# Performance work log

Measured on AMD Instinct MI355X. Metric: run time of the kernel, lower is better.

The kernel has to match this reference:

```python
"""One inference step (DEPTH layers) of a hybrid decoder trunk with Hymba-style parallel head groups.

Each layer: RMSNorm -> ONE combined input projection whose columns are split between
  group A: HGRN2 gated linear recurrence with state expansion (8 heads, key dim 128, value dim 128)
  group B: Conformer convolution module (GLU -> causal depthwise conv width 31 -> per-token
           group norm over channel groups -> swish)
-> concat over groups -> ONE output projection (which also acts as the Conformer's final
pointwise projection) -> residual; RMSNorm -> SwiGLU FFN -> residual. One final RMSNorm.
16 learned meta tokens are prepended to prompt sequences and dropped from y_prompt.

Inputs:
  x_prompt   (BATCH, SEQ, D_MODEL)
  x_sample   (DEC_BATCH, DEC_SEQ, D_MODEL)
  state_hgrn (DEPTH, DEC_BATCH, A_HEADS, A_DK, A_DV)   recurrent matrix state of group A
  state_conv (DEPTH, DEC_BATCH, CONV_W-1, B_WIDTH)     last 30 depthwise-conv input rows of group B
  + weights.
Outputs (tuple):
  y_prompt              (BATCH, SEQ, D_MODEL)
  y_sample              (DEC_BATCH, DEC_SEQ, D_MODEL)
  new_state_hgrn_prompt (DEPTH, BATCH, A_HEADS, A_DK, A_DV)
  new_state_conv_prompt (DEPTH, BATCH, CONV_W-1, B_WIDTH)
  new_state_hgrn_sample (DEPTH, DEC_BATCH, A_HEADS, A_DK, A_DV)
  new_state_conv_sample (DEPTH, DEC_BATCH, CONV_W-1, B_WIDTH)
"""
import jax, jax.numpy as jnp
from jax import lax

D_MODEL = 2048
BATCH = 4
SEQ = 2048
DEPTH = 1
DEC_BATCH = 128
DEC_SEQ = 1

N_META = 16
MIX_WIDTH = D_MODEL
A_WIDTH = MIX_WIDTH // 2
B_WIDTH = MIX_WIDTH - A_WIDTH
A_EXPAND = 128
A_HEADS = A_WIDTH // A_EXPAND
A_DK = A_EXPAND
A_DV = A_WIDTH // A_HEADS
CHUNK = 64
CONV_W = 31
B_GROUPS = 8
D_FF = -(-8 * D_MODEL // (3 * 256)) * 256
IN_COLS = 4 * A_WIDTH + 2 * B_WIDTH
EPS = 1e-6


def _rmsnorm(x, g):
    xf = x.astype(jnp.float32)
    y = xf * lax.rsqrt(jnp.mean(xf * xf, axis=-1, keepdims=True) + EPS)
    return (y * g.astype(jnp.float32)).astype(x.dtype)


def _gla_chunk(S0, q, k, v, logf):
    """Exact causal gated linear recurrence over one chunk.
    S_t = diag(f_t) S_{t-1} + k_t v_t^T,  o_t = S_t^T q_t.
    q,k,logf: (B,H,C,dk)  v: (B,H,C,dv)  S0: (B,H,dk,dv)"""
    C = q.shape[2]
    b = jnp.cumsum(logf, axis=2)
    mask = jnp.tril(jnp.ones((C, C), dtype=bool))[None, None, :, :, None]
    diff = b[:, :, :, None, :] - b[:, :, None, :, :]
    decay = jnp.exp(jnp.where(mask, diff, -jnp.inf))
    scores = jnp.einsum('bhtk,bhsk,bhtsk->bhts', q, k, decay)
    o = jnp.einsum('bhts,bhsv->bhtv', scores, v) + \
        jnp.einsum('bhtk,bhkv->bhtv', q * jnp.exp(b), S0)
    b_last = b[:, :, -1, :]
    S_new = jnp.exp(b_last)[..., None] * S0 + \
        jnp.einsum('bhsk,bhsv->bhkv', k * jnp.exp(b_last[:, :, None, :] - b), v)
    return o, S_new


def _hgrn_prompt(q, k, v, logf):
    """Prompt sequences: meta tokens form their own leading chunk, real tokens follow in CHUNK blocks."""
    B, H, T, _ = q.shape
    S0 = jnp.zeros((B, H, A_DK, A_DV), jnp.float32)
    o_meta, S = _gla_chunk(S0, q[:, :, :N_META], k[:, :, :N_META], v[:, :, :N_META], logf[:, :, :N_META])
    n_chunks = (T - N_META) // CHUNK

    def to_chunks(t):
        t = t[:, :, N_META:]
        return t.reshape(B, H, n_chunks, CHUNK, t.shape[-1]).transpose(2, 0, 1, 3, 4)

    def step(S_c, xs):
        qc, kc, vc, fc = xs
        o_c, S_n = _gla_chunk(S_c, qc, kc, vc, fc)
        return S_n, o_c

    S, o_rest = lax.scan(step, S, (to_chunks(q), to_chunks(k), to_chunks(v), to_chunks(logf)))
    o_rest = o_rest.transpose(1, 2, 0, 3, 4).reshape(B, H, n_chunks * CHUNK, A_DV)
    return jnp.concatenate([o_meta, o_rest], axis=2), S


def _layer(h, conv_buf, S0, is_prompt, lb, g_mix, w_in, hgrn_g, conv_w, conv_b, gn_g, gn_b,
           w_out, g_ffn, w_gate, w_up, w_down):
    B, T, _ = h.shape
    f32 = jnp.float32
    z = _rmsnorm(h, g_mix) @ w_in
    q, f, i, og, ga, gb = jnp.split(
        z, [A_WIDTH, 2 * A_WIDTH, 3 * A_WIDTH, 4 * A_WIDTH, 4 * A_WIDTH + B_WIDTH], axis=-1)

    def heads(t, d):
        return t.reshape(B, T, A_HEADS, d).transpose(0, 2, 1, 3).astype(f32)

    fgate = lb + (1.0 - lb) * jax.nn.sigmoid(f.astype(f32))
    qh = jax.nn.silu(heads(q, A_DK))
    kh = heads(1.0 - fgate, A_DK)
    logf = heads(jnp.log(fgate), A_DK)
    vh = heads(i, A_DV)
    if is_prompt:
        o, S_new = _hgrn_prompt(qh, kh, vh, logf)
    else:
        o, S_new = _gla_chunk(S0.astype(f32), qh, kh, vh, logf)
    o = o.transpose(0, 2, 1, 3)
    o = o * lax.rsqrt(jnp.mean(o * o, axis=-1, keepdims=True) + EPS) * hgrn_g.astype(f32).reshape(A_HEADS, A_DV)
    o_a = o.reshape(B, T, A_WIDTH) * jax.nn.silu(og.astype(f32))

    u = ga.astype(f32) * jax.nn.sigmoid(gb.astype(f32))
    ucat = jnp.concatenate([conv_buf.astype(f32), u], axis=1)
    c = lax.conv_general_dilated(ucat, conv_w.astype(f32)[:, None, :], window_strides=(1,),
                                 padding='VALID', dimension_numbers=('NWC', 'WIO', 'NWC'),
                                 feature_group_count=B_WIDTH) + conv_b.astype(f32)
    new_buf = ucat[:, -(CONV_W - 1):]
    cg = c.reshape(B, T, B_GROUPS, B_WIDTH // B_GROUPS)
    mu = jnp.mean(cg, axis=-1, keepdims=True)
    var = jnp.mean(jnp.square(cg - mu), axis=-1, keepdims=True)
    cn = ((cg - mu) * lax.rsqrt(var + EPS)).reshape(B, T, B_WIDTH) * gn_g.astype(f32) + gn_b.astype(f32)
    o_b = jax.nn.silu(cn)

    h = h + jnp.concatenate([o_a, o_b], axis=-1).astype(h.dtype) @ w_out

    hf = _rmsnorm(h, g_ffn)
    h = h + (jax.nn.silu(hf @ w_gate) * (hf @ w_up)) @ w_down
    return h, S_new, new_buf


def setup_inputs(seed: int = 0) -> dict:
    key = jax.random.key(seed)
    ks = jax.random.split(key, 20)
    n = jax.random.normal
    return {
        "x_prompt": n(ks[0], (BATCH, SEQ, D_MODEL), jnp.float32),
        "x_sample": n(ks[1], (DEC_BATCH, DEC_SEQ, D_MODEL), jnp.float32),
        "state_hgrn": 0.3 * n(ks[2], (DEPTH, DEC_BATCH, A_HEADS, A_DK, A_DV), jnp.float32),
        "state_conv": n(ks[3], (DEPTH, DEC_BATCH, CONV_W - 1, B_WIDTH), jnp.float32),
        "meta_tokens": n(ks[4], (N_META, D_MODEL), jnp.float32),
        "norm_mix_g": 1.0 + 0.02 * n(ks[5], (DEPTH, D_MODEL), jnp.float32),
        "w_in": n(ks[6], (DEPTH, D_MODEL, IN_COLS), jnp.float32) * D_MODEL ** -0.5,
        "lb_logits": 0.5 * n(ks[7], (DEPTH + 1, A_WIDTH), jnp.float32),
        "hgrn_norm_g": 1.0 + 0.02 * n(ks[8], (DEPTH, A_WIDTH), jnp.float32),
        "conv_w": n(ks[9], (DEPTH, CONV_W, B_WIDTH), jnp.float32) * CONV_W ** -0.5,
        "conv_b": 0.02 * n(ks[10], (DEPTH, B_WIDTH), jnp.float32),
        "gn_g": 1.0 + 0.02 * n(ks[11], (DEPTH, B_WIDTH), jnp.float32),
        "gn_b": 0.02 * n(ks[12], (DEPTH, B_WIDTH), jnp.float32),
        "w_out": n(ks[13], (DEPTH, MIX_WIDTH, D_MODEL), jnp.float32) * MIX_WIDTH ** -0.5,
        "norm_ffn_g": 1.0 + 0.02 * n(ks[14], (DEPTH, D_MODEL), jnp.float32),
        "w_ffn_gate": n(ks[15], (DEPTH, D_MODEL, D_FF), jnp.float32) * D_MODEL ** -0.5,
        "w_ffn_up": n(ks[16], (DEPTH, D_MODEL, D_FF), jnp.float32) * D_MODEL ** -0.5,
        "w_ffn_down": n(ks[17], (DEPTH, D_FF, D_MODEL), jnp.float32) * D_FF ** -0.5,
        "norm_final_g": 1.0 + 0.02 * n(ks[18], (D_MODEL,), jnp.float32),
    }


def reference(x_prompt, x_sample, state_hgrn, state_conv, meta_tokens, norm_mix_g, w_in, lb_logits,
              hgrn_norm_g, conv_w, conv_b, gn_g, gn_b, w_out, norm_ffn_g, w_ffn_gate, w_ffn_up,
              w_ffn_down, norm_final_g):
    lb_all = jnp.cumsum(jax.nn.softmax(lb_logits.astype(jnp.float32), axis=0), axis=0)

    hp = jnp.concatenate(
        [jnp.broadcast_to(meta_tokens.astype(x_prompt.dtype)[None], (x_prompt.shape[0], N_META, D_MODEL)), x_prompt],
        axis=1)
    hs = x_sample
    zero_buf = jnp.zeros((x_prompt.shape[0], CONV_W - 1, B_WIDTH), jnp.float32)

    sp_list, cp_list, ss_list, cs_list = [], [], [], []
    for l in range(DEPTH):
        p = (lb_all[l], norm_mix_g[l], w_in[l], hgrn_norm_g[l], conv_w[l], conv_b[l], gn_g[l], gn_b[l],
             w_out[l], norm_ffn_g[l], w_ffn_gate[l], w_ffn_up[l], w_ffn_down[l])
        hp, S_p, buf_p = _layer(hp, zero_buf, None, True, *p)
        hs, S_s, buf_s = _layer(hs, state_conv[l], state_hgrn[l], False, *p)
        sp_list.append(S_p.astype(x_prompt.dtype))
        cp_list.append(buf_p.astype(x_prompt.dtype))
        ss_list.append(S_s.astype(x_sample.dtype))
        cs_list.append(buf_s.astype(x_sample.dtype))

    y_prompt = _rmsnorm(hp, norm_final_g)[:, N_META:]
    y_sample = _rmsnorm(hs, norm_final_g)
    new_state_hgrn_prompt = jnp.stack(sp_list)
    new_state_conv_prompt = jnp.stack(cp_list)
    new_state_hgrn_sample = jnp.stack(ss_list)
    new_state_conv_sample = jnp.stack(cs_list)
    return (y_prompt, y_sample, new_state_hgrn_prompt, new_state_conv_prompt, new_state_hgrn_sample, new_state_conv_sample)
```

## Files before the change

### kernel.hip

```cpp
#include <hip/hip_runtime.h>
#include <hip/hip_cooperative_groups.h>
#include <cstdio>
#include <cstdint>
namespace cg = cooperative_groups;
namespace pg8 {
#define PG8_LAS __attribute__((address_space(3)))
typedef unsigned short bf16_t;
typedef short bf16x8 __attribute__((ext_vector_type(8)));
typedef float f32x4 __attribute__((ext_vector_type(4)));
typedef unsigned u32x4 __attribute__((ext_vector_type(4)));
constexpr int BM = 256, BK = 64, HALF = 128, HTB = HALF * BK * 2  , STAGE_BYTES = 8 * HTB, NXCD = 8, WGM = 8;

__host__ __device__ __forceinline__ int lds_byte(int r, int c) { const int st = (r >> 4) * 2 + (c >> 5), rr = r & 15, cc = c & 31, ob = rr * 64 + cc * 2; return st * 1024 + (ob ^ (((ob >> 9) & 1) << 5)); }
__host__ __device__ __forceinline__ void stage_rc(int b, int& R, int& C) { const int st = b / 1024, sb = b % 1024, swz = sb ^ (((sb >> 9) & 1) << 5); R = (st >> 1) * 16 + swz / 64; C = (st & 1) * 32 + (swz % 64) / 2; }
__host__ __device__ __forceinline__ int perm32(int rho) { const int n = rho >> 4, i = rho & 15; return 8 * (i >> 2) + 4 * n + (i & 3); }

struct Unit { int pm, pn; };
struct Gemm { const bf16_t* A; const bf16_t* Bt; int M, N, K; };

struct StaticOrder {
    int nM, nN, nwg, G, c;
    __host__ __device__ void init(int M, int N, int G_, int c_) { nM = M / BM; nN = N / BM; nwg = nM * nN; G = G_; c = c_; }
    __host__ __device__ bool next(int i, Unit& u) const {
        const long L = (long)i * G + c; if (L >= nwg) return false;
        int wgid = (int)L; { const int q = nwg / NXCD, r = nwg % NXCD, xcd = wgid % NXCD, off = wgid / NXCD; wgid = (xcd < r ? xcd * (q + 1) : r * (q + 1) + (xcd - r) * q) + off; }
        const int nig = WGM * nN, gid = wgid / nig, fm = gid * WGM, gsz = (nM - fm) < WGM ? (nM - fm) : WGM;
        u.pm = fm + ((wgid % nig) % gsz); u.pn = (wgid % nig) / gsz; return true;
    }
    __device__ __forceinline__ void a_ready(const Unit&) const {}
    __device__ __forceinline__ void done(const Unit&) const {}
};
__device__ __forceinline__ unsigned cvt_pk_bf16(float lo, float hi) { unsigned r; asm volatile("v_cvt_pk_bf16_f32 %0, %1, %2" : "=v"(r) : "v"(lo), "v"(hi)); return r; }
template <class Epi, class Sched, bool ALIGN_EPI = false, bool SP2 = false>
__device__ __forceinline__ void gemm_phase(PG8_LAS unsigned char* lds, const Gemm g, const Sched& S, const Epi& E) {
    const int tid = threadIdx.x, wid = __builtin_amdgcn_readfirstlane(tid >> 6), lane = tid & 63, wr = wid >> 2, wc = wid & 3, fr = lane & 15, fq = lane >> 4;
    const int K = g.K, nt = K / BK;
    unsigned voffA[2], voffB[2];
#pragma unroll
    for (int i = 0; i < 2; ++i) { int R, C; stage_rc(tid * 16 + i * 8192, R, C); const int Rb = Epi::PERM ? ((R & ~31) + perm32(R & 31)) : R;
        voffA[i] = (unsigned)(R * K + C) * 2u; voffB[i] = (unsigned)(Rb * K + C) * 2u; }
    const size_t kstep = (size_t)(BK * 2);
    const size_t hstep = (size_t)HALF * K * 2;
    const size_t tstep = 2 * hstep;
    const unsigned ldsw = (unsigned)wid * 1024u;
    const int aoff = lds_byte(wr * 64 + fr, fq * 8), boff = lds_byte(wc * 32 + fr, fq * 8);
#define PG8_SA(b, h) (((b) * 2 + (h)) * HTB)
#define PG8_SB(b, h) ((4 + (b) * 2 + (h)) * HTB)
#define PG8_STAGE(bufoff, gbase, voff) do { _Pragma("unroll") for (int _i = 0; _i < 2; ++_i) \
        __builtin_amdgcn_global_load_lds((const unsigned*)((const char*)(gbase) + (voff)[_i]), (PG8_LAS unsigned*)(lds + (bufoff) + ldsw + _i * 8192), 16, 0, 0); } while (0)
#define PG8_LDA(dst, b, h) do { _Pragma("unroll") for (int m = 0; m < 4; ++m) _Pragma("unroll") for (int k = 0; k < 2; ++k) dst[m][k] = *(const PG8_LAS bf16x8*)(lds + PG8_SA(b, h) + aoff + m * 2048 + k * 1024); } while (0)
#define PG8_LDB(dst, b, h) do { _Pragma("unroll") for (int n = 0; n < 2; ++n) _Pragma("unroll") for (int k = 0; k < 2; ++k) dst[n][k] = *(const PG8_LAS bf16x8*)(lds + PG8_SB(b, h) + boff + n * 2048 + k * 1024); } while (0)
#define PG8_MMA(ai, bj, At, Bt) do { __builtin_amdgcn_s_setprio(1); _Pragma("unroll") for (int m = 0; m < 4; ++m) _Pragma("unroll") for (int n = 0; n < 2; ++n) _Pragma("unroll") for (int k = 0; k < 2; ++k) \
        acc[ai][bj][m][n] = __builtin_amdgcn_mfma_f32_16x16x32_bf16(Bt[n][k], At[m][k], acc[ai][bj][m][n], 0, 0, 0); __builtin_amdgcn_s_setprio(0); } while (0)
#define PG8_WAIT_V(n) asm volatile("s_waitcnt vmcnt(" #n ")" ::: "memory")
#define PG8_WAIT_L(n) asm volatile("s_waitcnt lgkmcnt(" #n ")" ::: "memory")
#define PG8_BAR __builtin_amdgcn_s_barrier()
#define PG8_SCHED __builtin_amdgcn_sched_barrier(0)
    Unit cur, nxt; int ui = 0;
    if (!S.next(0, cur)) return;
    f32x4 acc[2][2][4][2];
#pragma unroll
    for (int a = 0; a < 2; ++a)
#pragma unroll
        for (int b = 0; b < 2; ++b)
#pragma unroll
            for (int m = 0; m < 4; ++m)
#pragma unroll
                for (int n = 0; n < 2; ++n) acc[a][b][m][n] = (f32x4){0.f, 0.f, 0.f, 0.f};
    bf16x8 At[4][2], B0[2][2], B1[2][2];
    const char* cA = (const char*)g.A + (size_t)cur.pm * tstep; const char* cB = (const char*)g.Bt + (size_t)cur.pn * tstep;
    S.a_ready(cur);
    if constexpr (SP2) {
        PG8_STAGE(PG8_SB(0, 0), cB, voffB); PG8_STAGE(PG8_SB(0, 1), cB + hstep, voffB); PG8_STAGE(PG8_SA(0, 0), cA, voffA); PG8_STAGE(PG8_SA(0, 1), cA + hstep, voffA);
        if (wr == 1) PG8_BAR;
        PG8_WAIT_V(2); PG8_BAR;
        PG8_STAGE(PG8_SB(1, 0), cB + kstep, voffB); PG8_STAGE(PG8_SA(1, 0), cA + kstep, voffA); PG8_STAGE(PG8_SB(1, 1), cB + hstep + kstep, voffB);
        PG8_WAIT_V(6); PG8_BAR;
    } else {
        PG8_STAGE(PG8_SB(0, 0), cB, voffB); PG8_STAGE(PG8_SA(0, 0), cA, voffA); PG8_STAGE(PG8_SB(0, 1), cB + hstep, voffB); PG8_STAGE(PG8_SA(0, 1), cA + hstep, voffA);
        if (wr == 1) PG8_BAR;
        PG8_WAIT_V(4); PG8_BAR;
        PG8_STAGE(PG8_SB(1, 0), cB + kstep, voffB); PG8_STAGE(PG8_SA(1, 0), cA + kstep, voffA); PG8_STAGE(PG8_SB(1, 1), cB + hstep + kstep, voffB);
        PG8_WAIT_V(6); PG8_BAR;
    }
    for (;;) {
        const bool has_next = S.next(ui + 1, nxt);
        const char* nA = has_next ? (const char*)g.A + (size_t)nxt.pm * tstep : cA; const char* nB = has_next ? (const char*)g.Bt + (size_t)nxt.pn * tstep : cB;
        for (int t = 0; t < nt; t += 2) {
            const bool last = (t == nt - 2);
            const char* a1 = cA + (size_t)(t + 1) * kstep;
            const char* a2 = last ? nA : cA + (size_t)(t + 2) * kstep; const char* b2 = last ? nB : cB + (size_t)(t + 2) * kstep;
            const char* a3 = a2 + kstep; const char* b3 = b2 + kstep;
            if (last && has_next) S.a_ready(nxt);
            if constexpr (SP2) {
            PG8_LDB(B0, 0, 0); PG8_LDB(B1, 0, 1); PG8_SCHED; PG8_LDA(At, 0, 0); PG8_STAGE(PG8_SA(1, 1), a1 + hstep, voffA);
            PG8_WAIT_V(8); PG8_WAIT_L(0); PG8_BAR; PG8_MMA(0, 0, At, B0); PG8_MMA(0, 1, At, B1); PG8_BAR; PG8_SCHED;
            PG8_LDA(At, 0, 1); PG8_STAGE(PG8_SB(0, 0), b2, voffB); PG8_STAGE(PG8_SB(0, 1), b2 + hstep, voffB); PG8_STAGE(PG8_SA(0, 0), a2, voffA);
            PG8_WAIT_V(8); PG8_WAIT_L(0); PG8_BAR; PG8_MMA(1, 0, At, B0); PG8_MMA(1, 1, At, B1); PG8_BAR; PG8_SCHED;
            PG8_LDB(B0, 1, 0); PG8_LDB(B1, 1, 1); PG8_SCHED; PG8_LDA(At, 1, 0); PG8_STAGE(PG8_SA(0, 1), a2 + hstep, voffA);
            PG8_WAIT_V(8); PG8_WAIT_L(0); PG8_BAR; PG8_MMA(0, 0, At, B0); PG8_MMA(0, 1, At, B1); PG8_BAR; PG8_SCHED;
            PG8_LDA(At, 1, 1); PG8_STAGE(PG8_SB(1, 0), b3, voffB); PG8_STAGE(PG8_SB(1, 1), b3 + hstep, voffB); PG8_STAGE(PG8_SA(1, 0), a3, voffA);
            PG8_WAIT_V(8); PG8_WAIT_L(0); PG8_BAR; PG8_MMA(1, 0, At, B0); PG8_MMA(1, 1, At, B1); PG8_BAR; PG8_SCHED;
            } else {
            PG8_LDB(B0, 0, 0); PG8_SCHED; PG8_LDA(At, 0, 0); PG8_STAGE(PG8_SA(1, 1), a1 + hstep, voffA);
            PG8_WAIT_L(8); PG8_BAR; PG8_WAIT_L(0); PG8_MMA(0, 0, At, B0); PG8_BAR; PG8_SCHED;
            PG8_LDB(B1, 0, 1); PG8_STAGE(PG8_SB(0, 0), b2, voffB);
            PG8_BAR; PG8_WAIT_L(0); PG8_MMA(0, 1, At, B1); PG8_BAR;
            PG8_LDA(At, 0, 1); PG8_STAGE(PG8_SA(0, 0), a2, voffA);
            PG8_BAR; PG8_WAIT_L(0); PG8_MMA(1, 0, At, B0); PG8_BAR; PG8_SCHED;
            PG8_STAGE(PG8_SB(0, 1), b2 + hstep, voffB);
            PG8_WAIT_V(6); PG8_BAR; PG8_MMA(1, 1, At, B1); PG8_BAR;
            PG8_LDB(B0, 1, 0); PG8_SCHED; PG8_LDA(At, 1, 0); PG8_STAGE(PG8_SA(0, 1), a2 + hstep, voffA);
            PG8_WAIT_L(8); PG8_BAR; PG8_WAIT_L(0); PG8_MMA(0, 0, At, B0); PG8_BAR; PG8_SCHED;
            PG8_LDB(B1, 1, 1); PG8_STAGE(PG8_SB(1, 0), b3, voffB);
            PG8_BAR; PG8_WAIT_L(0); PG8_MMA(0, 1, At, B1); PG8_BAR;
            PG8_LDA(At, 1, 1); PG8_STAGE(PG8_SA(1, 0), a3, voffA);
            PG8_BAR; PG8_WAIT_L(0); PG8_MMA(1, 0, At, B0); PG8_BAR; PG8_SCHED;
            PG8_STAGE(PG8_SB(1, 1), b3 + hstep, voffB);
            PG8_WAIT_V(6); PG8_BAR; PG8_MMA(1, 1, At, B1); PG8_BAR;
            }
        }
        if constexpr (ALIGN_EPI) { if (wr == 0) PG8_BAR; }
        if constexpr (!Epi::AFTER_DRAIN) { E(acc, cur, wr, wc, fr, fq); S.done(cur); }
        if (!has_next) break;
#pragma unroll
        for (int a = 0; a < 2; ++a)
#pragma unroll
            for (int b = 0; b < 2; ++b)
#pragma unroll
                for (int m = 0; m < 4; ++m)
#pragma unroll
                    for (int n = 0; n < 2; ++n) acc[a][b][m][n] = (f32x4){0.f, 0.f, 0.f, 0.f};
        cur = nxt; cA = nA; cB = nB; ++ui;
        if constexpr (ALIGN_EPI) { if (wr == 1) PG8_BAR; }
    }
    PG8_WAIT_V(0);
    if constexpr (!ALIGN_EPI) { if (wr == 0) PG8_BAR; }
    PG8_BAR;
    if constexpr (Epi::AFTER_DRAIN) { E.fused(acc, cur, wr, wc, fr, fq, lds, wid, lane); S.done(cur); }
#undef PG8_SA
#undef PG8_SB
#undef PG8_STAGE
#undef PG8_LDA
#undef PG8_LDB
#undef PG8_MMA
#undef PG8_WAIT_V
#undef PG8_WAIT_L
#undef PG8_BAR
#undef PG8_SCHED
}
}

constexpr int D = 2048, NB = 4, SEQ = 2048, NMETA = 16, TP = SEQ + NMETA, MPROMPT = NB * TP, NS = 128, MREAL = MPROMPT + NS, MP = 8448;
constexpr int AW = 1024, NH = 8, NCHUNK = 33, CW = 31, FF = 5632, NIN = 6144, NITEM = NB * NH * NCHUNK;
constexpr float EPS = 1e-6f;
static_assert(MP % 256 == 0 && MP >= MREAL, "row padding");

constexpr size_t MiB = 1u << 20;
constexpr size_t WS_CTL = 0;
constexpr size_t WS_WIN = 1 * MiB, WS_WOUT = 25 * MiB, WS_WGU = 33 * MiB, WS_WD = 77 * MiB;
constexpr size_t WS_XN = 99 * MiB;
constexpr size_t WS_A2 = 132 * MiB;
constexpr size_t WS_QS = 165 * MiB, WS_V = WS_QS + 16896 * 1024, WS_G = WS_V + 16896 * 1024, WS_U = WS_G + 16896 * 1024;
constexpr size_t WS_LF = 231 * MiB;
constexpr size_t WS_SB = 264 * MiB;
constexpr size_t WS_AC = 297 * MiB;
constexpr size_t WS_A4 = 165 * MiB;
constexpr size_t WS_END = 298 * MiB;
static_assert(WS_A4 + (size_t)MP * FF * 2 <= WS_AC && WS_SB + (size_t)NITEM * 32768 <= WS_AC && WS_LF + (size_t)MP * 1024 * 4 <= WS_SB, "ws map");

constexpr int LDS_BYTES = 147456, LDS_MISC = 131072;
constexpr size_t WS_BAR = 256 * 1024, BAR_BYTES = 16384;
#define LAS __attribute__((address_space(3)))
typedef unsigned short bf16;
typedef unsigned v4u __attribute__((ext_vector_type(4)));
typedef unsigned v2u __attribute__((ext_vector_type(2)));
typedef float f32x4 __attribute__((ext_vector_type(4)));
typedef short bf16x8 __attribute__((ext_vector_type(8)));

__device__ __forceinline__ unsigned f2bf(float f) { unsigned u = __builtin_bit_cast(unsigned, f); return (u + 0x7fffu + ((u >> 16) & 1u)) >> 16; }
__device__ __forceinline__ unsigned pk2(float lo, float hi) { return f2bf(lo) | (f2bf(hi) << 16); }
__device__ __forceinline__ float bf2f(unsigned b) { return __builtin_bit_cast(float, b << 16); }
__device__ __forceinline__ float bflo(unsigned w) { return __builtin_bit_cast(float, w << 16); }
__device__ __forceinline__ float bfhi(unsigned w) { return __builtin_bit_cast(float, w & 0xffff0000u); }
__device__ __forceinline__ float sigmoidf_(float x) { return 1.f / (1.f + __expf(-x)); }
__device__ __forceinline__ float siluf_(float x) { return x / (1.f + __expf(-x)); }
__device__ __forceinline__ float wave_sum(float v) {
#pragma unroll
    for (int o = 1; o < 64; o <<= 1) v += __shfl_xor(v, o);
    return v;
}

struct Args { const float* in[19]; float* out; unsigned char* ws; int ph_lo, ph_hi; };
enum { I_XP = 0, I_XS, I_SH, I_SC, I_META, I_GMIX, I_WIN, I_LB, I_HG, I_CWT, I_CB, I_GNG, I_GNB, I_WOUT, I_GFFN, I_WG, I_WU, I_WD, I_GFIN };
constexpr size_t O_YP = 0, O_YS = (size_t)NB * SEQ * D, O_SHP = O_YS + (size_t)NS * D, O_SCP = O_SHP + (size_t)NB * NH * 128 * 128,
                 O_SHS = O_SCP + (size_t)NB * 30 * 1024, O_SCS = O_SHS + (size_t)NS * NH * 128 * 128, O_END = O_SCS + (size_t)NS * 30 * 1024;

struct RowMap { const float* xp; const float* xs; const float* meta; float* out; };
__device__ __forceinline__ const float* src_row(const RowMap& R, int r) {
    if (r >= MPROMPT) return R.xs + (size_t)(r - MPROMPT) * D;
    const int b = r / TP, t = r - b * TP;
    return t < NMETA ? R.meta + (size_t)t * D : R.xp + ((size_t)b * SEQ + (t - NMETA)) * D;
}
__device__ __forceinline__ float* out_row(const RowMap& R, int r) {
    if (r >= MPROMPT) return R.out + O_YS + (size_t)(r - MPROMPT) * D;
    const int b = r / TP, t = r - b * TP;
    return t < NMETA ? nullptr : R.out + O_YP + ((size_t)b * SEQ + (t - NMETA)) * D;
}

using pg8::Unit;
struct EpiIn {
    static constexpr bool PERM = true, AFTER_DRAIN = false;
    bf16* Qs; float* LF; bf16* V; bf16* G; bf16* U; const float* lbv;
    __device__ __forceinline__ void operator()(const f32x4 (&acc)[2][2][4][2], const Unit& u, int wr, int wc, int fr, int fq) const {
        const int row0 = u.pm * 256 + wr * 64 + fr;
        if (u.pn >= 16) {
            const int c0 = (u.pn - 16) * 128 + wc * 32 + 8 * fq;
#pragma unroll
            for (int ai = 0; ai < 2; ++ai)
#pragma unroll
                for (int m = 0; m < 4; ++m) {
// ... 60 lines not shown
        f32x4 gv[2][2];
#pragma unroll
        for (int bj = 0; bj < 2; ++bj)
#pragma unroll
            for (int n = 0; n < 2; ++n) gv[bj][n] = *(const f32x4*)(gffn + c0 + bj * 128 + 4 * n);
#pragma unroll
        for (int ai = 0; ai < 2; ++ai)
#pragma unroll
            for (int m = 0; m < 4; ++m) {
                const int row = row0 + ai * 128 + m * 16;
                float ss = 0.f;
                if (row < MREAL) {
                    const float* src = src_row(R, row) + c0; float* dst = out_row(R, row);
#pragma unroll
                    for (int bj = 0; bj < 2; ++bj) {
                        f32x4 h[2];
#pragma unroll
                        for (int n = 0; n < 2; ++n) { h[n] = acc[ai][bj][m][n] + *(const f32x4*)(src + bj * 128 + 4 * n);
                            ss += (h[n][0] * h[n][0] + h[n][1] * h[n][1]) + (h[n][2] * h[n][2] + h[n][3] * h[n][3]);
                            if (dst) *(f32x4*)(dst + c0 + bj * 128 + 4 * n) = h[n]; }
                        const f32x4 a = h[0] * gv[bj][0], b = h[1] * gv[bj][1];
                        v4u w; w.x = pg8::cvt_pk_bf16(a[0], a[1]); w.y = pg8::cvt_pk_bf16(a[2], a[3]); w.z = pg8::cvt_pk_bf16(b[0], b[1]); w.w = pg8::cvt_pk_bf16(b[2], b[3]);
                        *(v4u*)(A3 + (size_t)row * D + c0 + bj * 128) = w;
                    }
                }
                ss += __shfl_xor(ss, 16); ss += __shfl_xor(ss, 32);
                if (fq == 0 && row < MREAL) atomicAdd(rowss + row, ss);
            }
    }
};

struct EpiGU {
    static constexpr bool PERM = true, AFTER_DRAIN = false;
    const float* rowss; bf16* A4;
    __device__ __forceinline__ void operator()(const f32x4 (&acc)[2][2][4][2], const Unit& u, int wr, int wc, int fr, int fq) const {
        const int row0 = u.pm * 256 + wr * 64 + fr, c0 = u.pn * 128 + wc * 32 + 8 * fq;
#pragma unroll
        for (int ai = 0; ai < 2; ++ai)
#pragma unroll
            for (int m = 0; m < 4; ++m) {
                const int row = row0 + ai * 128 + m * 16;
                const float rstd = rsqrtf(rowss[row] * (1.f / D) + EPS);
                float o[8];
#pragma unroll
                for (int n = 0; n < 2; ++n)
#pragma unroll
                    for (int j = 0; j < 4; ++j) o[n * 4 + j] = siluf_(acc[ai][0][m][n][j] * rstd) * (acc[ai][1][m][n][j] * rstd);
                v4u w; w.x = pg8::cvt_pk_bf16(o[0], o[1]); w.y = pg8::cvt_pk_bf16(o[2], o[3]); w.z = pg8::cvt_pk_bf16(o[4], o[5]); w.w = pg8::cvt_pk_bf16(o[6], o[7]);
                *(v4u*)(A4 + (size_t)row * FF + c0) = w;
            }
    }
};

struct EpiDown {
    static constexpr bool PERM = true, AFTER_DRAIN = false;
    RowMap R; float* rowss;
    __device__ __forceinline__ void operator()(const f32x4 (&acc)[2][2][4][2], const Unit& u, int wr, int wc, int fr, int fq) const {
        const int row0 = u.pm * 256 + wr * 64 + fr, c0 = u.pn * 256 + wc * 32 + 8 * fq;
#pragma unroll
        for (int ai = 0; ai < 2; ++ai)
#pragma unroll
            for (int m = 0; m < 4; ++m) {
                const int row = row0 + ai * 128 + m * 16;
                float ss = 0.f;
                float* dst = row < MREAL ? out_row(R, row) : nullptr;
                if (dst) {
#pragma unroll
                    for (int bj = 0; bj < 2; ++bj)
#pragma unroll
                        for (int n = 0; n < 2; ++n) { f32x4* p = (f32x4*)(dst + c0 + bj * 128 + 4 * n); const f32x4 h = *p + acc[ai][bj][m][n];
                            ss += (h[0] * h[0] + h[1] * h[1]) + (h[2] * h[2] + h[3] * h[3]); *p = h; }
                }
                ss += __shfl_xor(ss, 16); ss += __shfl_xor(ss, 32);
                if (fq == 0 && dst) atomicAdd(rowss + row, ss);
            }
    }
};

__device__ __forceinline__ void p0_transpose_item(const float* W, int K, int N, bf16* WT, int k0, int n0, int drow0, LAS float* scr, int lane) {
#pragma unroll 8
    for (int i = 0; i < 32; ++i) { const int kk = 2 * i + (lane >> 5); scr[kk * 33 + (lane & 31)] = W[(size_t)(k0 + kk) * N + n0 + (lane & 31)]; }
    asm volatile("s_waitcnt lgkmcnt(0)" ::: "memory");
    const int c = lane & 7;
#pragma unroll
    for (int j = 0; j < 4; ++j) { const int n = (lane >> 3) + 8 * j; const LAS float* s = scr + (8 * c) * 33 + n;
        v4u o; o.x = pk2(s[0 * 33], s[1 * 33]); o.y = pk2(s[2 * 33], s[3 * 33]); o.z = pk2(s[4 * 33], s[5 * 33]); o.w = pk2(s[6 * 33], s[7 * 33]);
        *(v4u*)(WT + (size_t)(drow0 + n) * K + k0 + 8 * c) = o; }
    asm volatile("s_waitcnt lgkmcnt(0)" ::: "memory");
}
__device__ __forceinline__ int glu_row(int n0) {
    if (n0 < 4096) return n0;
    if (n0 < 5120) { const int c = n0 - 4096; return 4096 + (c >> 7) * 256 + (c & 127); }
    const int c = n0 - 5120; return 4096 + (c >> 7) * 256 + 128 + (c & 127);
}
__device__ __forceinline__ void p0_prologue(const Args& a, LAS unsigned char* lds, int tid, int lane, int wave) {
    unsigned char* ws = a.ws;
    LAS float* scr = (LAS float*)(lds + wave * 16384);
    const int gw = blockIdx.x * 8 + wave, NGW = gridDim.x * 8;
    constexpr int I_IN = (D / 64) * (NIN / 32), I_OUT = (D / 64) * (D / 32), I_G = (D / 64) * (FF / 32), I_DN = (FF / 64) * (D / 32);
    constexpr int NITEMS = I_IN + I_OUT + 2 * I_G + I_DN;
    for (int it = gw; it < NITEMS; it += NGW) {
        int r = it;
        if (r < I_IN) { const int nblk = NIN / 32, kb = r / nblk, nb = r % nblk; p0_transpose_item(a.in[I_WIN], D, NIN, (bf16*)(ws + WS_WIN), 64 * kb, 32 * nb, glu_row(32 * nb), scr, lane); continue; } r -= I_IN;
        if (r < I_OUT) { const int nblk = D / 32, kb = r / nblk, nb = r % nblk; p0_transpose_item(a.in[I_WOUT], D, D, (bf16*)(ws + WS_WOUT), 64 * kb, 32 * nb, 32 * nb, scr, lane); continue; } r -= I_OUT;
        if (r < I_G) { const int nblk = FF / 32, kb = r / nblk, nb = r % nblk, n0 = 32 * nb; p0_transpose_item(a.in[I_WG], D, FF, (bf16*)(ws + WS_WGU), 64 * kb, n0, (n0 >> 7) * 256 + (n0 & 127), scr, lane); continue; } r -= I_G;
        if (r < I_G) { const int nblk = FF / 32, kb = r / nblk, nb = r % nblk, n0 = 32 * nb; p0_transpose_item(a.in[I_WU], D, FF, (bf16*)(ws + WS_WGU), 64 * kb, n0, (n0 >> 7) * 256 + 128 + (n0 & 127), scr, lane); continue; } r -= I_G;
        { const int nblk = D / 32, kb = r / nblk, nb = r % nblk; p0_transpose_item(a.in[I_WD], FF, D, (bf16*)(ws + WS_WD), 64 * kb, 32 * nb, 32 * nb, scr, lane); }
    }
    RowMap R{a.in[I_XP], a.in[I_XS], a.in[I_META], a.out};
    const float* gm = a.in[I_GMIX]; bf16* XN = (bf16*)(ws + WS_XN);
    for (int m = gw; m < MP; m += NGW) {
        v4u* o = (v4u*)(XN + (size_t)m * D) + lane;
        if (m >= MREAL) {
#pragma unroll
            for (int j = 0; j < 4; ++j) o[64 * j] = (v4u){0u, 0u, 0u, 0u};
            continue; }
        const f32x4* xr = (const f32x4*)src_row(R, m);
        f32x4 v[8]; float s = 0.f;
#pragma unroll
        for (int j = 0; j < 4; ++j) { v[2 * j] = xr[2 * lane + 128 * j]; v[2 * j + 1] = xr[2 * lane + 128 * j + 1]; }
#pragma unroll
        for (int j = 0; j < 8; ++j) s += (v[j][0] * v[j][0] + v[j][1] * v[j][1]) + (v[j][2] * v[j][2] + v[j][3] * v[j][3]);
        const float rstd = rsqrtf(wave_sum(s) * (1.f / D) + EPS);
#pragma unroll
        for (int j = 0; j < 4; ++j) { const f32x4 g0 = ((const f32x4*)gm)[2 * lane + 128 * j], g1 = ((const f32x4*)gm)[2 * lane + 128 * j + 1];
            const f32x4 a0 = v[2 * j] * rstd * g0, a1 = v[2 * j + 1] * rstd * g1;
            v4u w; w.x = pk2(a0[0], a0[1]); w.y = pk2(a0[2], a0[3]); w.z = pk2(a1[0], a1[1]); w.w = pk2(a1[2], a1[3]);
// ... 240 lines not shown
    for (int it = blockIdx.x; it < NS * 2; it += gridDim.x) {
        const int sb = it >> 1, ch = (it & 1) * 512 + tid;
        const float* st = sc + (size_t)sb * 30 * 1024 + ch; float* ot = o + (size_t)sb * 30 * 1024 + ch;
        const float un = bf2f(U[(size_t)(MPROMPT + sb) * 1024 + ch]);
        float s = cb[ch];
#pragma unroll
        for (int j = 0; j < 30; ++j) { const float x = st[j * 1024]; s += cw[j * 1024 + ch] * x; if (j >= 1) ot[(j - 1) * 1024] = x; }
        s += cw[30 * 1024 + ch] * un; ot[29 * 1024] = un;
        const float s1 = wave_sum(s), s2 = wave_sum(s * s);
        if (lane == 0) { red[wave * 2] = s1; red[wave * 2 + 1] = s2; }
        __syncthreads();
        const float a1 = red[wave * 2] + red[(wave ^ 1) * 2], a2 = red[wave * 2 + 1] + red[(wave ^ 1) * 2 + 1];
        const float mu = a1 * (1.f / 128.f), var = fmaxf(a2 * (1.f / 128.f) - mu * mu, 0.f);
        const float cn = (s - mu) * rsqrtf(var + EPS) * gng[ch] + gnb[ch];
        A2[(size_t)(MPROMPT + sb) * D + 1024 + ch] = (bf16)f2bf(siluf_(cn));
        __syncthreads();
    }
}
__device__ __forceinline__ void hgrn_sample(const Args& a, LAS unsigned char* lds, int tid, int lane, int wave) {
    unsigned char* ws = a.ws;
    const float* LF = (const float*)(ws + WS_LF); const bf16* V = (const bf16*)(ws + WS_V); const bf16* Qs = (const bf16*)(ws + WS_QS); const bf16* G = (const bf16*)(ws + WS_G);
    bf16* A2 = (bf16*)(ws + WS_A2); const float* hg = a.in[I_HG]; const float* S0 = a.in[I_SH]; float* So = a.out + O_SHS;
    LAS float* qf = (LAS float*)lds;
    LAS float* red = (LAS float*)(lds + 4096);
    LAS float* r2 = (LAS float*)(lds + 4096 + 8192);
    for (int it = blockIdx.x; it < NS * NH; it += gridDim.x) {
        const int sb = it >> 3, h = it & 7; const size_t row = (size_t)(MPROMPT + sb);
        if (tid < 128) { const size_t idx = row * 1024 + h * 128 + tid; const float f = __expf(LF[idx]);
            qf[tid] = bf2f(Qs[idx]); qf[128 + tid] = f; qf[256 + tid] = 1.f - f; qf[384 + tid] = bf2f(V[idx]); }
        __syncthreads();
        const int v4 = tid & 31, ks = tid >> 5;
        const f32x4 vv = *(const LAS f32x4*)(qf + 384 + 4 * v4);
        const float* sp = S0 + (size_t)it * 16384; float* so = So + (size_t)it * 16384;
        f32x4 o = (f32x4){0.f, 0.f, 0.f, 0.f};
#pragma unroll
        for (int i = 0; i < 8; ++i) { const int k = ks * 8 + i; const f32x4 s = *(const f32x4*)(sp + k * 128 + 4 * v4);
            const f32x4 sn = s * qf[128 + k] + vv * qf[256 + k]; *(f32x4*)(so + k * 128 + 4 * v4) = sn; o += sn * qf[k]; }
        *(LAS f32x4*)(red + ks * 128 + 4 * v4) = o;
        __syncthreads();
        float ov = 0.f;
        if (tid < 128) {
#pragma unroll
            for (int j = 0; j < 16; ++j) ov += red[j * 128 + tid];
            const float ss = wave_sum(ov * ov); if (lane == 0) r2[wave] = ss; }
        __syncthreads();
        if (tid < 128) { const float rstd = rsqrtf((r2[0] + r2[1]) * (1.f / 128.f) + EPS); const size_t idx = row * 1024 + h * 128 + tid;
            A2[row * D + h * 128 + tid] = (bf16)f2bf(ov * rstd * hg[h * 128 + tid] * bf2f(G[idx])); }
        __syncthreads();
    }
}

__device__ __forceinline__ void final_norm(const Args& a, int lane, int wave) {
    RowMap R{a.in[I_XP], a.in[I_XS], a.in[I_META], a.out};
    const float* rowss = (const float*)(a.ws + WS_CTL) + 32768; const f32x4* g = (const f32x4*)a.in[I_GFIN];
    for (int m = blockIdx.x * 8 + wave; m < MREAL; m += gridDim.x * 8) {
        float* dst = out_row(R, m); if (!dst) continue;
        const float rstd = rsqrtf(rowss[m] * (1.f / D) + EPS);
        f32x4* p = (f32x4*)dst + lane;
#pragma unroll
        for (int j = 0; j < 8; ++j) p[64 * j] = p[64 * j] * rstd * g[lane + 64 * j];
    }
}

#define XB_TMO      128
#define XB_XCNT(j)  (256  + 64 * (j))
#define XB_XSUB(j)  (1280 + 64 * (j))
#define XB_XGEN(j)  (2304 + 64 * (j))
#define XB_TOP      3328
#define XB_TOPGEN   3392
#define XCD_BAR_WORDS 3456
#define XB_SPIN_CAP (1u << 18)

__device__ __forceinline__ unsigned xb_ld(unsigned* p)              { return __hip_atomic_load(p, __ATOMIC_RELAXED, __HIP_MEMORY_SCOPE_AGENT); }
__device__ __forceinline__ unsigned xb_add(unsigned* p, unsigned v) { return __hip_atomic_fetch_add(p, v, __ATOMIC_RELAXED, __HIP_MEMORY_SCOPE_AGENT); }
__device__ __forceinline__ unsigned xb_xcc_id() { return (unsigned)__builtin_amdgcn_s_getreg((3 << 11) | 20) & 0xFu; }
#define XB_SPIN(cond, bar) do { unsigned _sp = 0; while (cond) { __builtin_amdgcn_s_sleep(1); \
    if ((++_sp & 255u) == 0u) { if (xb_ld(&(bar)[XB_TMO])) break; if (_sp > XB_SPIN_CAP) { atomicAdd(&(bar)[XB_TMO], 1u); break; } } } } while (0)

struct XcdBarrier {
    unsigned* bar; unsigned x;
    volatile LAS unsigned* st;
};

__device__ __forceinline__ XcdBarrier xcd_barrier_post(unsigned* bar, volatile LAS unsigned* st) {
    XcdBarrier b; b.bar = bar; b.x = xb_xcc_id(); b.st = st;
    if (threadIdx.x == 0) (void)xb_add(&bar[XB_XCNT(b.x)], 1u);
    return b;
}
__device__ __forceinline__ void xcd_barrier_complete(unsigned* bar, unsigned x, unsigned& nloc, unsigned& nx) {
    const unsigned G = gridDim.x * gridDim.y * gridDim.z;
    unsigned sum, cnt, mine, sp = 0u;
    for (;;) {
        sum = 0u; cnt = 0u; mine = 0u;
#pragma unroll
        for (unsigned j = 0; j < 16; ++j) { const unsigned c = xb_ld(&bar[XB_XCNT(j)]); sum += c; cnt += (c > 0u) ? 1u : 0u; mine = (j == x) ? c : mine; }
        if (sum == G) break;
        __builtin_amdgcn_s_sleep(1);
        if ((++sp & 255u) == 0u) { if (xb_ld(&bar[XB_TMO])) break; if (sp > XB_SPIN_CAP) { atomicAdd(&bar[XB_TMO], 1u); break; } }
    }
    nloc = mine > 0u ? mine : 1u; nx = cnt > 0u ? cnt : 1u;
}

__device__ __forceinline__ void xcd_barrier(const XcdBarrier& b) {
    asm volatile("s_waitcnt vmcnt(0)" ::: "memory");
    __syncthreads();
    if (threadIdx.x == 0) {
        unsigned* bar = b.bar;
        __builtin_amdgcn_s_waitcnt(0);
        unsigned nloc = b.st[0], nx = b.st[1];
        if (nloc == 0u) { xcd_barrier_complete(bar, b.x, nloc, nx); b.st[0] = nloc; b.st[1] = nx; }
        const unsigned old = xb_add(&bar[XB_XSUB(b.x)], 1u);
        const unsigned gen = old / nloc;
        if (old + 1u == (gen + 1u) * nloc) {
            __builtin_amdgcn_fence(__ATOMIC_RELEASE, "agent");
            asm volatile("s_waitcnt vmcnt(0)" ::: "memory");
            const unsigned og = xb_add(&bar[XB_TOP], 1u);
            const unsigned tg = og / nx;
            if (og + 1u == (tg + 1u) * nx) xb_add(&bar[XB_TOPGEN], 1u);
            else XB_SPIN(xb_ld(&bar[XB_TOPGEN]) == tg, bar);
            __builtin_amdgcn_fence(__ATOMIC_ACQUIRE, "agent");
            xb_add(&bar[XB_XGEN(b.x)], 1u);
            asm volatile("s_waitcnt vmcnt(0)" ::: "memory");
        } else {
            XB_SPIN(xb_ld(&bar[XB_XGEN(b.x)]) == gen, bar);
            __builtin_amdgcn_fence(__ATOMIC_ACQUIRE, "agent");
            asm volatile("s_waitcnt vmcnt(0)" ::: "memory");
        }
    }
    __syncthreads();
}

constexpr int NPHASE = 9;
#ifndef REP_P0
#define REP_P0 1
#endif
#ifndef REP_G1
#define REP_G1 1
#endif
#ifndef REP_P2
#define REP_P2 1
#endif
#ifndef REP_SYNC
#define REP_SYNC 1
#endif
__global__ void __launch_bounds__(512, 2) hymba_fwd(Args args) {
    extern __shared__ __attribute__((aligned(16))) unsigned char lds_raw[];
    LAS unsigned char* lds = (LAS unsigned char*)lds_raw;
    cg::grid_group grid = cg::this_grid();
    const int tid = threadIdx.x, lane = tid & 63, wave = __builtin_amdgcn_readfirstlane(tid >> 6);
    unsigned char* ws = args.ws;
    const int lo = args.ph_lo, hi = args.ph_hi;
#define IN(k) (lo <= (k) && (k) < hi)
#define SEAM(k) do { if (IN(k) && IN((k) + 1)) { for (int rep_ = 0; rep_ < REP_SYNC; ++rep_) xcd_barrier(bar); } } while (0)
    RowMap R{args.in[I_XP], args.in[I_XS], args.in[I_META], args.out};
    if (lo < 0) grid.sync();
    if (tid < 64) ((LAS unsigned*)(lds + LDS_MISC))[tid] = 0u;
    __syncthreads();
    XcdBarrier bar; bar.bar = (unsigned*)(ws + WS_BAR); bar.x = 0; bar.st = nullptr;
    if (hi - lo > 1) bar = xcd_barrier_post((unsigned*)(ws + WS_BAR), (volatile LAS unsigned*)(lds + LDS_MISC) + 8);
    if (IN(0)) { for (int rep = 0; rep < REP_P0; ++rep) p0_prologue(args, lds, tid, lane, wave); }
    SEAM(0);
    if (IN(1)) for (int rep = 0; rep < REP_G1; ++rep) {
        pg8::Gemm g{(const bf16*)(ws + WS_XN), (const bf16*)(ws + WS_WIN), MP, NIN, D}; pg8::StaticOrder S; S.init(MP, NIN, gridDim.x, (int)blockIdx.x);
        EpiIn E{(bf16*)(ws + WS_QS), (float*)(ws + WS_LF), (bf16*)(ws + WS_V), (bf16*)(ws + WS_G), (bf16*)(ws + WS_U), (const float*)(ws + WS_CTL)};
        pg8::gemm_phase<EpiIn, pg8::StaticOrder, true, true>(lds, g, S, E);
    }
    SEAM(1);
    if (IN(2)) for (int rep = 0; rep < REP_P2; ++rep) { hgrn_local(args, lds, tid, lane, wave); conv_prompt(args, lds, tid, lane, wave); conv_sample(args, lds, tid, lane, wave); hgrn_sample(args, lds, tid, lane, wave); }
    SEAM(2);
    if (IN(3)) { hgrn_scan(args, tid); }
    SEAM(3);
    if (IN(4)) for (int rep = 0; rep < REP_P2; ++rep) { hgrn_out(args, lds, tid, lane, wave); }
    SEAM(4);
    if (IN(5)) {
        pg8::Gemm g{(const bf16*)(ws + WS_A2), (const bf16*)(ws + WS_WOUT), MP, D, D}; pg8::StaticOrder S; S.init(MP, D, gridDim.x, (int)blockIdx.x);
        EpiOut E{R, (bf16*)(ws + WS_XN), args.in[I_GFFN], (float*)(ws + WS_CTL) + 16384};
        pg8::gemm_phase<EpiOut, pg8::StaticOrder, true, true>(lds, g, S, E);
    }
    SEAM(5);
    if (IN(6)) {
        pg8::Gemm g{(const bf16*)(ws + WS_XN), (const bf16*)(ws + WS_WGU), MP, 2 * FF, D}; pg8::StaticOrder S; S.init(MP, 2 * FF, gridDim.x, (int)blockIdx.x);
        EpiGU E{(const float*)(ws + WS_CTL) + 16384, (bf16*)(ws + WS_A4)};
        pg8::gemm_phase<EpiGU, pg8::StaticOrder, true, true>(lds, g, S, E);
    }
    SEAM(6);
    if (IN(7)) {
        pg8::Gemm g{(const bf16*)(ws + WS_A4), (const bf16*)(ws + WS_WD), MP, D, FF}; pg8::StaticOrder S; S.init(MP, D, gridDim.x, (int)blockIdx.x);
        EpiDown E{R, (float*)(ws + WS_CTL) + 32768};
        pg8::gemm_phase<EpiDown, pg8::StaticOrder, true, true>(lds, g, S, E);
    }
    SEAM(7);
    if (IN(8)) { final_norm(args, lane, wave); }
#undef IN
#undef SEAM
}

#ifndef MK_N_LAUNCHES
#define MK_N_LAUNCHES 1
#endif
extern "C" void kernel_launch(void* const* d_in, const int* in_sizes, int n_in, void* d_out, int out_size, void* d_ws, size_t ws_size, hipStream_t stream) {
    static int grid = 0;
    if (grid == 0) {
        if (n_in != 19 || (size_t)out_size != O_END || ws_size < WS_END) { fprintf(stderr, "kernel_launch: unexpected shapes: n_in %d out %d ws %zu (need %zu)\n", n_in, out_size, ws_size, (size_t)WS_END); grid = -1; return; }
        int dev = 0, cus = 0, per_cu = 0;
        if (hipGetDevice(&dev) != hipSuccess || hipDeviceGetAttribute(&cus, hipDeviceAttributeMultiprocessorCount, dev) != hipSuccess) { grid = -1; return; }
        if (hipFuncSetAttribute((const void*)hymba_fwd, hipFuncAttributeMaxDynamicSharedMemorySize, LDS_BYTES) != hipSuccess) { fprintf(stderr, "kernel_launch: hipFuncSetAttribute failed\n"); grid = -1; return; }
        if (hipOccupancyMaxActiveBlocksPerMultiprocessor(&per_cu, (const void*)hymba_fwd, 512, LDS_BYTES) != hipSuccess || per_cu < 1) { fprintf(stderr, "kernel_launch: occupancy query failed (%d)\n", per_cu); (void)hipGetLastError(); grid = -1; return; }
        grid = cus * per_cu;
        fprintf(stderr, "kernel_launch: grid %d (%d CUs x %d)\n", grid, cus, per_cu);
    }
    if (grid < 0) return;
    if (hipMemsetAsync((char*)d_ws + WS_BAR, 0, BAR_BYTES, stream) != hipSuccess) { fprintf(stderr, "kernel_launch: memset failed\n"); return; }
    Args a{};
    for (int i = 0; i < 19; ++i) a.in[i] = (const float*)d_in[i];
    a.out = (float*)d_out; a.ws = (unsigned char*)d_ws;
#if MK_N_LAUNCHES == 1
    a.ph_lo = 0; a.ph_hi = NPHASE;
    void* kargs[] = {&a};
    hipError_t e = hipLaunchCooperativeKernel((const void*)hymba_fwd, dim3(grid), dim3(512), kargs, LDS_BYTES, stream);
    if (e != hipSuccess) fprintf(stderr, "kernel_launch: cooperative launch failed: %s (grid %d)\n", hipGetErrorString(e), grid);
#else
    for (int p = 0; p < NPHASE; ++p) { a.ph_lo = p; a.ph_hi = p + 1; hipLaunchKernelGGL(hymba_fwd, dim3(grid), dim3(512), LDS_BYTES, stream, a); }
#endif
}
```

Before: 1.351 ms.

## Split-K the down-projection tail tile row and fold reduction into final norm

```diff
diff --git a/kernel.hip b/kernel.hip
--- a/kernel.hip
+++ b/kernel.hip
@@ -15,17 +15,17 @@
 __host__ __device__ __forceinline__ void stage_rc(int b, int& R, int& C) { const int st = b / 1024, sb = b % 1024, swz = sb ^ (((sb >> 9) & 1) << 5); R = (st >> 1) * 16 + swz / 64; C = (st & 1) * 32 + (swz % 64) / 2; }
 __host__ __device__ __forceinline__ int perm32(int rho) { const int n = rho >> 4, i = rho & 15; return 8 * (i >> 2) + 4 * n + (i & 3); }
 
-struct Unit { int pm, pn; };
+struct Unit { int pm, pn, k0, nt; };
 struct Gemm { const bf16_t* A; const bf16_t* Bt; int M, N, K; };
 
 struct StaticOrder {
-    int nM, nN, nwg, G, c;
-    __host__ __device__ void init(int M, int N, int G_, int c_) { nM = M / BM; nN = N / BM; nwg = nM * nN; G = G_; c = c_; }
+    int nM, nN, nwg, G, c, ntf;
+    __host__ __device__ void init(int M, int N, int G_, int c_, int K_) { nM = M / BM; nN = N / BM; nwg = nM * nN; G = G_; c = c_; ntf = K_ / BK; }
     __host__ __device__ bool next(int i, Unit& u) const {
         const long L = (long)i * G + c; if (L >= nwg) return false;
         int wgid = (int)L; { const int q = nwg / NXCD, r = nwg % NXCD, xcd = wgid % NXCD, off = wgid / NXCD; wgid = (xcd < r ? xcd * (q + 1) : r * (q + 1) + (xcd - r) * q) + off; }
         const int nig = WGM * nN, gid = wgid / nig, fm = gid * WGM, gsz = (nM - fm) < WGM ? (nM - fm) : WGM;
-        u.pm = fm + ((wgid % nig) % gsz); u.pn = (wgid % nig) / gsz; return true;
+        u.pm = fm + ((wgid % nig) % gsz); u.pn = (wgid % nig) / gsz; u.k0 = 0; u.nt = ntf; return true;
     }
     __device__ __forceinline__ void a_ready(const Unit&) const {}
     __device__ __forceinline__ void done(const Unit&) const {}
@@ -34,7 +34,7 @@
 template <class Epi, class Sched, bool ALIGN_EPI = false, bool SP2 = false>
 __device__ __forceinline__ void gemm_phase(PG8_LAS unsigned char* lds, const Gemm g, const Sched& S, const Epi& E) {
     const int tid = threadIdx.x, wid = __builtin_amdgcn_readfirstlane(tid >> 6), lane = tid & 63, wr = wid >> 2, wc = wid & 3, fr = lane & 15, fq = lane >> 4;
-    const int K = g.K, nt = K / BK;
+    const int K = g.K;
     unsigned voffA[2], voffB[2];
 #pragma unroll
     for (int i = 0; i < 2; ++i) { int R, C; stage_rc(tid * 16 + i * 8192, R, C); const int Rb = Epi::PERM ? ((R & ~31) + perm32(R & 31)) : R;
@@ -68,7 +68,7 @@
 #pragma unroll
                 for (int n = 0; n < 2; ++n) acc[a][b][m][n] = (f32x4){0.f, 0.f, 0.f, 0.f};
     bf16x8 At[4][2], B0[2][2], B1[2][2];
-    const char* cA = (const char*)g.A + (size_t)cur.pm * tstep; const char* cB = (const char*)g.Bt + (size_t)cur.pn * tstep;
+    const char* cA = (const char*)g.A + (size_t)cur.pm * tstep + (size_t)cur.k0 * 2; const char* cB = (const char*)g.Bt + (size_t)cur.pn * tstep + (size_t)cur.k0 * 2;
     S.a_ready(cur);
     if constexpr (SP2) {
         PG8_STAGE(PG8_SB(0, 0), cB, voffB); PG8_STAGE(PG8_SB(0, 1), cB + hstep, voffB); PG8_STAGE(PG8_SA(0, 0), cA, voffA); PG8_STAGE(PG8_SA(0, 1), cA + hstep, voffA);
@@ -85,7 +85,8 @@
     }
     for (;;) {
         const bool has_next = S.next(ui + 1, nxt);
-        const char* nA = has_next ? (const char*)g.A + (size_t)nxt.pm * tstep : cA; const char* nB = has_next ? (const char*)g.Bt + (size_t)nxt.pn * tstep : cB;
+        const char* nA = has_next ? (const char*)g.A + (size_t)nxt.pm * tstep + (size_t)nxt.k0 * 2 : cA; const char* nB = has_next ? (const char*)g.Bt + (size_t)nxt.pn * tstep + (size_t)nxt.k0 * 2 : cB;
+        const int nt = cur.nt;
         for (int t = 0; t < nt; t += 2) {
             const bool last = (t == nt - 2);
             const char* a1 = cA + (size_t)(t + 1) * kstep;
@@ -167,6 +168,7 @@
 constexpr size_t WS_AC = 297 * MiB;
 constexpr size_t WS_A4 = 165 * MiB;
 constexpr size_t WS_END = 298 * MiB;
+constexpr size_t WS_PART = WS_WIN;
 static_assert(WS_A4 + (size_t)MP * FF * 2 <= WS_AC && WS_SB + (size_t)NITEM * 32768 <= WS_AC && WS_LF + (size_t)MP * 1024 * 4 <= WS_SB, "ws map");
 
 constexpr int LDS_BYTES = 147456, LDS_MISC = 131072;
@@ -333,27 +335,46 @@
     }
 };
 
+constexpr int MAIN_ROWS = 8192, NSLICE = 11, SLICE_NT = 8;
+static_assert(NSLICE * SLICE_NT * 64 == FF && MAIN_ROWS + 256 == MP, "down-proj split");
+struct SplitOrder : pg8::StaticOrder {
+    __host__ __device__ bool next(int i, Unit& u) const {
+        const long L = (long)i * G + c;
+        if (L < nwg) return pg8::StaticOrder::next(i, u);
+        const int j = (int)(L - nwg); if (j >= NSLICE * (D / 256)) return false;
+        u.pm = MAIN_ROWS / 256; u.pn = j & 7; u.k0 = (j >> 3) * (SLICE_NT * 64); u.nt = SLICE_NT; return true;
+    }
+};
 struct EpiDown {
     static constexpr bool PERM = true, AFTER_DRAIN = false;
-    RowMap R; float* rowss;
+    RowMap R; float* part;
     __device__ __forceinline__ void operator()(const f32x4 (&acc)[2][2][4][2], const Unit& u, int wr, int wc, int fr, int fq) const {
-        const int row0 = u.pm * 256 + wr * 64 + fr, c0 = u.pn * 256 + wc * 32 + 8 * fq;
+        const int c0 = u.pn * 256 + wc * 32 + 8 * fq;
+        if (u.nt == SLICE_NT) {
+            float* pb = part + ((size_t)(u.k0 / (SLICE_NT * 64)) * 256 + wr * 64 + fr) * D + c0;
+#pragma unroll
+            for (int ai = 0; ai < 2; ++ai)
+#pragma unroll
+                for (int m = 0; m < 4; ++m)
+#pragma unroll
+                    for (int bj = 0; bj < 2; ++bj)
+#pragma unroll
+                        for (int n = 0; n < 2; ++n) *(f32x4*)(pb + (size_t)(ai * 128 + m * 16) * D + bj * 128 + 4 * n) = acc[ai][bj][m][n];
+            return;
+        }
+        const int row0 = u.pm * 256 + wr * 64 + fr;
 #pragma unroll
         for (int ai = 0; ai < 2; ++ai)
 #pragma unroll
             for (int m = 0; m < 4; ++m) {
                 const int row = row0 + ai * 128 + m * 16;
-                float ss = 0.f;
                 float* dst = row < MREAL ? out_row(R, row) : nullptr;
                 if (dst) {
 #pragma unroll
                     for (int bj = 0; bj < 2; ++bj)
 #pragma unroll
-                        for (int n = 0; n < 2; ++n) { f32x4* p = (f32x4*)(dst + c0 + bj * 128 + 4 * n); const f32x4 h = *p + acc[ai][bj][m][n];
-                            ss += (h[0] * h[0] + h[1] * h[1]) + (h[2] * h[2] + h[3] * h[3]); *p = h; }
+                        for (int n = 0; n < 2; ++n) { f32x4* p = (f32x4*)(dst + c0 + bj * 128 + 4 * n); *p = *p + acc[ai][bj][m][n]; }
                 }
-                ss += __shfl_xor(ss, 16); ss += __shfl_xor(ss, 32);
-                if (fq == 0 && dst) atomicAdd(rowss + row, ss);
             }
     }
 };
@@ -700,13 +721,24 @@
 
 __device__ __forceinline__ void final_norm(const Args& a, int lane, int wave) {
     RowMap R{a.in[I_XP], a.in[I_XS], a.in[I_META], a.out};
-    const float* rowss = (const float*)(a.ws + WS_CTL) + 32768; const f32x4* g = (const f32x4*)a.in[I_GFIN];
+    const f32x4* g = (const f32x4*)a.in[I_GFIN]; const float* part = (const float*)(a.ws + WS_PART);
     for (int m = blockIdx.x * 8 + wave; m < MREAL; m += gridDim.x * 8) {
         float* dst = out_row(R, m); if (!dst) continue;
-        const float rstd = rsqrtf(rowss[m] * (1.f / D) + EPS);
         f32x4* p = (f32x4*)dst + lane;
-#pragma unroll
-        for (int j = 0; j < 8; ++j) p[64 * j] = p[64 * j] * rstd * g[lane + 64 * j];
+        f32x4 v[8];
+#pragma unroll
+        for (int j = 0; j < 8; ++j) v[j] = p[64 * j];
+        if (m >= MAIN_ROWS) {
+            for (int s = 0; s < NSLICE; ++s) { const f32x4* q = (const f32x4*)(part + ((size_t)s * 256 + (m - MAIN_ROWS)) * D) + lane;
+#pragma unroll
+                for (int j = 0; j < 8; ++j) v[j] += q[64 * j]; }
+        }
+        float ss = 0.f;
+#pragma unroll
+        for (int j = 0; j < 8; ++j) ss += (v[j][0] * v[j][0] + v[j][1] * v[j][1]) + (v[j][2] * v[j][2] + v[j][3] * v[j][3]);
+        const float rstd = rsqrtf(wave_sum(ss) * (1.f / D) + EPS);
+#pragma unroll
+        for (int j = 0; j < 8; ++j) p[64 * j] = v[j] * rstd * g[lane + 64 * j];
     }
 }
 
@@ -809,7 +841,7 @@
     if (IN(0)) { for (int rep = 0; rep < REP_P0; ++rep) p0_prologue(args, lds, tid, lane, wave); }
     SEAM(0);
     if (IN(1)) for (int rep = 0; rep < REP_G1; ++rep) {
-        pg8::Gemm g{(const bf16*)(ws + WS_XN), (const bf16*)(ws + WS_WIN), MP, NIN, D}; pg8::StaticOrder S; S.init(MP, NIN, gridDim.x, (int)blockIdx.x);
+        pg8::Gemm g{(const bf16*)(ws + WS_XN), (const bf16*)(ws + WS_WIN), MP, NIN, D}; pg8::StaticOrder S; S.init(MP, NIN, gridDim.x, (int)blockIdx.x, D);
         EpiIn E{(bf16*)(ws + WS_QS), (float*)(ws + WS_LF), (bf16*)(ws + WS_V), (bf16*)(ws + WS_G), (bf16*)(ws + WS_U), (const float*)(ws + WS_CTL)};
         pg8::gemm_phase<EpiIn, pg8::StaticOrder, true, true>(lds, g, S, E);
     }
@@ -821,21 +853,21 @@
     if (IN(4)) for (int rep = 0; rep < REP_P2; ++rep) { hgrn_out(args, lds, tid, lane, wave); }
     SEAM(4);
     if (IN(5)) {
-        pg8::Gemm g{(const bf16*)(ws + WS_A2), (const bf16*)(ws + WS_WOUT), MP, D, D}; pg8::StaticOrder S; S.init(MP, D, gridDim.x, (int)blockIdx.x);
+        pg8::Gemm g{(const bf16*)(ws + WS_A2), (const bf16*)(ws + WS_WOUT), MP, D, D}; pg8::StaticOrder S; S.init(MP, D, gridDim.x, (int)blockIdx.x, D);
         EpiOut E{R, (bf16*)(ws + WS_XN), args.in[I_GFFN], (float*)(ws + WS_CTL) + 16384};
         pg8::gemm_phase<EpiOut, pg8::StaticOrder, true, true>(lds, g, S, E);
     }
     SEAM(5);
     if (IN(6)) {
-        pg8::Gemm g{(const bf16*)(ws + WS_XN), (const bf16*)(ws + WS_WGU), MP, 2 * FF, D}; pg8::StaticOrder S; S.init(MP, 2 * FF, gridDim.x, (int)blockIdx.x);
+        pg8::Gemm g{(const bf16*)(ws + WS_XN), (const bf16*)(ws + WS_WGU), MP, 2 * FF, D}; pg8::StaticOrder S; S.init(MP, 2 * FF, gridDim.x, (int)blockIdx.x, D);
         EpiGU E{(const float*)(ws + WS_CTL) + 16384, (bf16*)(ws + WS_A4)};
         pg8::gemm_phase<EpiGU, pg8::StaticOrder, true, true>(lds, g, S, E);
     }
     SEAM(6);
     if (IN(7)) {
-        pg8::Gemm g{(const bf16*)(ws + WS_A4), (const bf16*)(ws + WS_WD), MP, D, FF}; pg8::StaticOrder S; S.init(MP, D, gridDim.x, (int)blockIdx.x);
-        EpiDown E{R, (float*)(ws + WS_CTL) + 32768};
-        pg8::gemm_phase<EpiDown, pg8::StaticOrder, true, true>(lds, g, S, E);
+        pg8::Gemm g{(const bf16*)(ws + WS_A4), (const bf16*)(ws + WS_WD), MP, D, FF}; SplitOrder S; S.init(MAIN_ROWS, D, gridDim.x, (int)blockIdx.x, FF);
+        EpiDown E{R, (float*)(ws + WS_PART)};
+        pg8::gemm_phase<EpiDown, SplitOrder, true, true>(lds, g, S, E);
     }
     SEAM(7);
     if (IN(8)) { final_norm(args, lane, wave); }
```

Result: faster. 1.282 ms (-5.1%).
